# Optimization experiments

Hardware: AMD Instinct MI355X
Metric: run time of the kernel (lower is better)

## Reference

```python
"""Hybrid decoder trunk: DEPTH layers of a Griffin-style parallel-branch hybrid block.

Each layer:
  h = RMSNorm(x)
  z = h @ W_in   (single combined projection; columns partitioned among all branches and the branch gates)
  branch A: chunked causal gMLP spatial gating (chunks of 128, 4 channel groups, lower-triangular 128x128 W_s)
  branch B: conv(4) -> RG-LRU (block-diagonal gates, a_t = sigmoid(L)^(8 r_t)) times GeLU gate branch
  branch C: sliding-window (128) GQA with QK-norm, partial rotary (first 16 of 64 dims, theta 5e5), per-head sinks
  branch D: 4-head cross-attention into 256 memory tokens (QK-norm, no rotary)
  each branch -> D_MODEL via its block of W_branch; merged as sum_b sigmoid(gate_b(h)) * p_b; then W_out; residual add
  x = x + W2 relu(W1 RMSNorm(x))^2   (squared-ReLU MLP, hidden 4*D_MODEL)

Inputs: x (BATCH, SEQ, D_MODEL), mem (BATCH, 256, D_MODEL), per-layer weights stacked on a leading DEPTH axis.
Output: (BATCH, SEQ, D_MODEL).
"""
import jax, jax.numpy as jnp
from jax import lax
import numpy as np

D_MODEL = 1024
BATCH = 2
SEQ = 8192
DEPTH = 4

N_MEM = 256
EPS = 1e-6
N_BRANCH = 4
BRANCH_W = D_MODEL // 2
GM_W = BRANCH_W
GM_GROUPS = 4
GM_CHUNK = 128
LRU_W = BRANCH_W
LRU_BLOCKS = 8
LRU_CONV = 4
LRU_C = 8.0
HEAD_DIM = 64
SWA_HEADS = BRANCH_W // HEAD_DIM
SWA_KV = 2
WINDOW = 128
ROPE_THETA = 500000.0
ROT_DIM = HEAD_DIM // 4
XA_HEADS = 4
XA_DIM = BRANCH_W // XA_HEADS
D_FF = 4 * D_MODEL

IN_SIZES = [2 * GM_W, 2 * LRU_W, SWA_HEADS * HEAD_DIM, SWA_KV * HEAD_DIM, SWA_KV * HEAD_DIM,
            XA_HEADS * XA_DIM, N_BRANCH * D_MODEL]
D_IN = sum(IN_SIZES)
IN_SPLITS = [int(v) for v in np.cumsum(IN_SIZES)[:-1]]


def rmsnorm(x, g):
    xf = x.astype(jnp.float32)
    y = xf * lax.rsqrt(jnp.mean(xf * xf, axis=-1, keepdims=True) + EPS)
    return (y * g.astype(jnp.float32)).astype(x.dtype)


def rope_tables(seq):
    pos = jnp.arange(seq, dtype=jnp.float32)
    inv = ROPE_THETA ** (-jnp.arange(0, ROT_DIM, 2, dtype=jnp.float32) / ROT_DIM)
    ang = pos[:, None] * inv[None, :]
    return jnp.cos(ang), jnp.sin(ang)


def partial_rope(x, cos, sin):
    xf = x.astype(jnp.float32)
    half = ROT_DIM // 2
    x1, x2, xp = xf[..., :half], xf[..., half:ROT_DIM], xf[..., ROT_DIM:]
    c = cos[None, :, None, :]
    s = sin[None, :, None, :]
    out = jnp.concatenate([x1 * c - x2 * s, x2 * c + x1 * s, xp], axis=-1)
    return out.astype(x.dtype)


def gmlp_branch(z, v_gain, ws, bs):
    B, S, _ = z.shape
    z = jax.nn.gelu(z)
    u, v = jnp.split(z, 2, axis=-1)
    v = rmsnorm(v, v_gain)
    nc = S // GM_CHUNK
    v = v.reshape(B, nc, GM_CHUNK, GM_GROUPS, GM_W // GM_GROUPS)
    causal = jnp.tril(jnp.ones((GM_CHUNK, GM_CHUNK), dtype=bool))
    w = jnp.where(causal[None], ws, jnp.zeros_like(ws))
    s = jnp.einsum('gts,bnsgc->bntgc', w, v) + bs.T[:, :, None]
    return u * s.reshape(B, S, GM_W)


def rglru_branch(z, conv_w, conv_b, wr, br, wi, bi, lam):
    B, S, _ = z.shape
    xb, gb = jnp.split(z, 2, axis=-1)
    xp = jnp.pad(xb, ((0, 0), (LRU_CONV - 1, 0), (0, 0)))
    xc = conv_b + xp[:, 0:S] * conv_w[0]
    for k in range(1, LRU_CONV):
        xc = xc + xp[:, k:k + S] * conv_w[k]
    xh = xc.reshape(B, S, LRU_BLOCKS, LRU_W // LRU_BLOCKS)
    r_gate = jax.nn.sigmoid(jnp.einsum('bshi,hij->bshj', xh, wr).reshape(B, S, LRU_W) + br)
    i_gate = jax.nn.sigmoid(jnp.einsum('bshi,hij->bshj', xh, wi).reshape(B, S, LRU_W) + bi)
    log_a = -LRU_C * r_gate.astype(jnp.float32) * jax.nn.softplus(-lam.astype(jnp.float32))
    a = jnp.exp(log_a)
    mult = jnp.sqrt(-jnp.expm1(2.0 * log_a))
    b_in = xc.astype(jnp.float32) * i_gate.astype(jnp.float32) * mult

    def combine(lhs, rhs):
        a1, b1 = lhs
        a2, b2 = rhs
        return a1 * a2, a2 * b1 + b2

    _, h = lax.associative_scan(combine, (a, b_in), axis=1)
    return jax.nn.gelu(gb) * h.astype(gb.dtype)


def swa_branch(q, k, v, q_gain, k_gain, sinks, cos, sin):
    B, S, _ = q.shape
    G = SWA_HEADS // SWA_KV
    nb = S // WINDOW
    q = partial_rope(rmsnorm(q.reshape(B, S, SWA_HEADS, HEAD_DIM), q_gain), cos, sin)
    k = partial_rope(rmsnorm(k.reshape(B, S, SWA_KV, HEAD_DIM), k_gain), cos, sin)
    v = v.reshape(B, S, SWA_KV, HEAD_DIM)
    qb = q.reshape(B, nb, WINDOW, SWA_KV, G, HEAD_DIM)
    kb = k.reshape(B, nb, WINDOW, SWA_KV, HEAD_DIM)
    vb = v.reshape(B, nb, WINDOW, SWA_KV, HEAD_DIM)
    pad = ((0, 0), (1, 0), (0, 0), (0, 0), (0, 0))
    kk = jnp.concatenate([jnp.pad(kb, pad)[:, :-1], kb], axis=2)
    vv = jnp.concatenate([jnp.pad(vb, pad)[:, :-1], vb], axis=2)
    scores = jnp.einsum('bnikgd,bnjkd->bnkgij', qb, kk).astype(jnp.float32) * (HEAD_DIM ** -0.5)
    qi = jnp.arange(WINDOW)[:, None]
    kj = jnp.arange(2 * WINDOW)[None, :]
    diff = qi + WINDOW - kj
    band = (diff >= 0) & (diff < WINDOW)
    first_ok = (jnp.arange(nb)[:, None, None] > 0) | (kj[None] >= WINDOW)
    valid = band[None] & first_ok
    scores = jnp.where(valid[None, :, None, None], scores, -jnp.inf)
    sink = sinks.astype(jnp.float32).reshape(SWA_KV, G)[None, None, :, :, None, None]
    m = jnp.maximum(jnp.max(scores, axis=-1, keepdims=True), sink)
    p = jnp.exp(scores - m)
    p = p / (jnp.sum(p, axis=-1, keepdims=True) + jnp.exp(sink - m))
    o = jnp.einsum('bnkgij,bnjkd->bnikgd', p.astype(vv.dtype), vv)
    return o.reshape(B, S, SWA_HEADS * HEAD_DIM)


def cross_branch(q, mem_n, w_kv, q_gain, k_gain):
    B, S, _ = q.shape
    M = mem_n.shape[1]
    q = rmsnorm(q.reshape(B, S, XA_HEADS, XA_DIM), q_gain)
    k, v = jnp.split(mem_n @ w_kv, 2, axis=-1)
    k = rmsnorm(k.reshape(B, M, XA_HEADS, XA_DIM), k_gain)
    v = v.reshape(B, M, XA_HEADS, XA_DIM)
    s = jnp.einsum('bshd,bmhd->bhsm', q, k).astype(jnp.float32) * (XA_DIM ** -0.5)
    p = jax.nn.softmax(s, axis=-1)
    o = jnp.einsum('bhsm,bmhd->bshd', p.astype(v.dtype), v)
    return o.reshape(B, S, XA_HEADS * XA_DIM)


def setup_inputs(seed: int = 0) -> dict:
    key = jax.random.key(seed)
    ks = jax.random.split(key, 32)
    f32 = jnp.float32
    nrm = lambda k, shape, scale: jax.random.normal(k, shape, f32) * scale
    gain = lambda k, shape: 1.0 + 0.01 * jax.random.normal(k, shape, f32)
    L = DEPTH
    a_c = jax.random.uniform(ks[12], (L, LRU_W), f32, 0.9, 0.999)
    a0 = a_c ** (1.0 / LRU_C)
    lam = jnp.log(a0) - jnp.log1p(-a0)
    return {
        "x": nrm(ks[0], (BATCH, SEQ, D_MODEL), 1.0),
        "mem": nrm(ks[1], (BATCH, N_MEM, D_MODEL), 1.0),
        "norm_mix": gain(ks[2], (L, D_MODEL)),
        "norm_mem": gain(ks[3], (L, D_MODEL)),
        "norm_mlp": gain(ks[4], (L, D_MODEL)),
        "w_in": nrm(ks[5], (L, D_MODEL, D_IN), D_MODEL ** -0.5),
        "b_gate": nrm(ks[6], (L, N_BRANCH, D_MODEL), 0.01),
        "gm_v_gain": gain(ks[7], (L, GM_W)),
        "gm_ws": nrm(ks[8], (L, GM_GROUPS, GM_CHUNK, GM_CHUNK), GM_CHUNK ** -0.5),
        "gm_bs": gain(ks[9], (L, GM_GROUPS, GM_CHUNK)),
        "lru_conv_w": nrm(ks[10], (L, LRU_CONV, LRU_W), LRU_CONV ** -0.5),
        "lru_conv_b": nrm(ks[11], (L, LRU_W), 0.01),
        "lru_wr": nrm(ks[13], (L, LRU_BLOCKS, LRU_W // LRU_BLOCKS, LRU_W // LRU_BLOCKS), (LRU_W // LRU_BLOCKS) ** -0.5),
        "lru_br": nrm(ks[14], (L, LRU_W), 0.01),
        "lru_wi": nrm(ks[15], (L, LRU_BLOCKS, LRU_W // LRU_BLOCKS, LRU_W // LRU_BLOCKS), (LRU_W // LRU_BLOCKS) ** -0.5),
        "lru_bi": nrm(ks[16], (L, LRU_W), 0.01),
        "lru_lambda": lam,
        "swa_q_gain": gain(ks[17], (L, HEAD_DIM)),
        "swa_k_gain": gain(ks[18], (L, HEAD_DIM)),
        "swa_sinks": nrm(ks[19], (L, SWA_HEADS), 0.5),
        "w_mem_kv": nrm(ks[20], (L, D_MODEL, 2 * XA_HEADS * XA_DIM), D_MODEL ** -0.5),
        "xa_q_gain": gain(ks[21], (L, XA_DIM)),
        "xa_k_gain": gain(ks[22], (L, XA_DIM)),
        "w_branch": nrm(ks[23], (L, N_BRANCH, BRANCH_W, D_MODEL), BRANCH_W ** -0.5),
        "w_out": nrm(ks[24], (L, D_MODEL, D_MODEL), D_MODEL ** -0.5),
        "w_ff1": nrm(ks[25], (L, D_MODEL, D_FF), D_MODEL ** -0.5),
        "w_ff2": nrm(ks[26], (L, D_FF, D_MODEL), D_FF ** -0.5),
    }


def reference(x, mem, norm_mix, norm_mem, norm_mlp, w_in, b_gate, gm_v_gain, gm_ws, gm_bs,
              lru_conv_w, lru_conv_b, lru_wr, lru_br, lru_wi, lru_bi, lru_lambda,
              swa_q_gain, swa_k_gain, swa_sinks, w_mem_kv, xa_q_gain, xa_k_gain,
              w_branch, w_out, w_ff1, w_ff2):
    B, S, D = x.shape
    cos, sin = rope_tables(S)
    for l in range(DEPTH):
        h = rmsnorm(x, norm_mix[l])
        z = h @ w_in[l]
        z_gm, z_lru, q_s, k_s, v_s, q_x, z_gate = jnp.split(z, IN_SPLITS, axis=-1)
        mem_n = rmsnorm(mem, norm_mem[l])
        o_gm = gmlp_branch(z_gm, gm_v_gain[l], gm_ws[l], gm_bs[l])
        o_lru = rglru_branch(z_lru, lru_conv_w[l], lru_conv_b[l], lru_wr[l], lru_br[l],
                             lru_wi[l], lru_bi[l], lru_lambda[l])
        o_swa = swa_branch(q_s, k_s, v_s, swa_q_gain[l], swa_k_gain[l], swa_sinks[l], cos, sin)
        o_xa = cross_branch(q_x, mem_n, w_mem_kv[l], xa_q_gain[l], xa_k_gain[l])
        o = jnp.stack([o_gm, o_lru, o_swa, o_xa], axis=2)
        p = jnp.einsum('bsnc,ncd->bsnd', o, w_branch[l])
        g = jax.nn.sigmoid(z_gate.reshape(B, S, N_BRANCH, D) + b_gate[l])
        x = x + jnp.sum(g * p, axis=2) @ w_out[l]
        h = rmsnorm(x, norm_mlp[l])
        x = x + jnp.square(jax.nn.relu(h @ w_ff1[l])) @ w_ff2[l]
    return x
```

## Files before the change

kernel.hip:

```cpp
#include <hip/hip_runtime.h>
#include <hip/hip_cooperative_groups.h>
#include <cstdio>
#include <cstdint>
namespace cg = cooperative_groups;

#define LAS __attribute__((address_space(3)))
#define GAS __attribute__((address_space(1)))
typedef unsigned short bf16_t;
typedef short bf16x8 __attribute__((ext_vector_type(8)));
typedef float f32x4 __attribute__((ext_vector_type(4)));
typedef unsigned u32x4 __attribute__((ext_vector_type(4)));
typedef unsigned u32x2 __attribute__((ext_vector_type(2)));

constexpr int M = 16384, D = 1024, DIN = 7424, NZA = 3328, NZG = 4096, FF = 4096, DEPTH = 4, NO = 2048;
constexpr float EPS = 1e-6f;
constexpr size_t MiB = 1u << 20;
constexpr size_t WS_CTL = 0, CTL_ZERO_BYTES = 64 * 1024;
constexpr size_t WS_WIN = 2 * MiB, WS_WBR = 17 * MiB, WS_WOUT = 21 * MiB, WS_WFF1 = 23 * MiB, WS_WFF2 = 31 * MiB, WS_WKV = 39 * MiB;
constexpr size_t WS_MEMN = 47 * MiB, WS_MEMKV = 48 * MiB, WS_SSQ = 52 * MiB, WS_CARRY = 53 * MiB, WS_XB = 54 * MiB;
constexpr size_t WS_ZA = 86 * MiB, WS_S = 86 * MiB, WS_MB = 150 * MiB, WS_ZG = 190 * MiB, WS_O = 318 * MiB, WS_LY = 382 * MiB, WS_LP = 414 * MiB, WS_MEMK = 446 * MiB, WS_MEMVT = 448 * MiB, WS_END = 450 * MiB;
static_assert(WS_ZA + (size_t)M * NZA * 2 <= WS_ZG && WS_MB + (size_t)M * D * 2 <= WS_ZG && WS_WIN + (size_t)DIN * D * 2 <= WS_WBR, "ws map");

constexpr int LDS_BYTES = 147456, MISC_OFF = LDS_BYTES - 256;

__device__ __forceinline__ float bf2f(bf16_t h) { return __uint_as_float((unsigned)h << 16); }
__device__ __forceinline__ unsigned f2bf(float f) { unsigned u = __float_as_uint(f); return (u + 0x7fffu + ((u >> 16) & 1u)) >> 16; }
__device__ __forceinline__ unsigned pk2(float lo, float hi) { return f2bf(lo) | (f2bf(hi) << 16); }
__device__ __forceinline__ unsigned cvt_pk_bf16(float lo, float hi) { unsigned r; asm volatile("v_cvt_pk_bf16_f32 %0, %1, %2" : "=v"(r) : "v"(lo), "v"(hi)); return r; }
#define UNPACK8(VV, f, o) do { (f)[(o) + 0] = __uint_as_float((VV)[0] << 16); (f)[(o) + 1] = __uint_as_float((VV)[0] & 0xffff0000u); (f)[(o) + 2] = __uint_as_float((VV)[1] << 16); (f)[(o) + 3] = __uint_as_float((VV)[1] & 0xffff0000u); \
    (f)[(o) + 4] = __uint_as_float((VV)[2] << 16); (f)[(o) + 5] = __uint_as_float((VV)[2] & 0xffff0000u); (f)[(o) + 6] = __uint_as_float((VV)[3] << 16); (f)[(o) + 7] = __uint_as_float((VV)[3] & 0xffff0000u); } while (0)
#define PACK8(f, o) ((u32x4){pk2((f)[(o) + 0], (f)[(o) + 1]), pk2((f)[(o) + 2], (f)[(o) + 3]), pk2((f)[(o) + 4], (f)[(o) + 5]), pk2((f)[(o) + 6], (f)[(o) + 7])})
__device__ __forceinline__ float gelu_t(float x) { const float u = 0.7978845608028654f * (x + 0.044715f * x * x * x); return x / (1.f + __expf(-2.f * u)); }
__device__ __forceinline__ float sigmoid_f(float x) { return 1.f / (1.f + __expf(-x)); }
__device__ __forceinline__ float row_rstd(const float* ssq, int row) {
    const f32x4* p = (const f32x4*)(ssq + (size_t)row * 16);
    const f32x4 a = p[0], b = p[1], c = p[2], d = p[3];
    const float s = (((a.x + a.y) + (a.z + a.w)) + ((b.x + b.y) + (b.z + b.w))) + (((c.x + c.y) + (c.z + c.w)) + ((d.x + d.y) + (d.z + d.w)));
    return rsqrtf(s * (1.f / 1024.f) + EPS);
}
#define LDS_WAIT() asm volatile("s_waitcnt lgkmcnt(0)" ::: "memory")
__device__ __forceinline__ int opaque_tid() { int t = threadIdx.x; asm volatile("" : "+v"(t)); return t; }

namespace pg8 {
constexpr int BM = 256, BK = 64, HALF = 128, HTB = HALF * BK * 2, STAGE_BYTES = 8 * HTB, NXCD = 8, WGM = 8;
__host__ __device__ __forceinline__ int lds_byte(int r, int c) { const int st = (r >> 4) * 2 + (c >> 5), rr = r & 15, cc = c & 31, ob = rr * 64 + cc * 2; return st * 1024 + (ob ^ (((ob >> 9) & 1) << 5)); }
__host__ __device__ __forceinline__ void stage_rc(int b, int& R, int& C) { const int st = b / 1024, sb = b % 1024, swz = sb ^ (((sb >> 9) & 1) << 5); R = (st >> 1) * 16 + swz / 64; C = (st & 1) * 32 + (swz % 64) / 2; }
__host__ __device__ __forceinline__ int perm32(int rho) { const int n = rho >> 4, i = rho & 15; return 8 * (i >> 2) + 4 * n + (i & 3); }

// ... 15 lines not shown
};
struct SchedMerge {
    SchedStd t;
    __device__ bool next(int i, Unit& u) const { if (!t.tile((long)(i >> 2) * t.G + t.c, u)) return false; u.b = i & 3; return true; }
    __device__ size_t aoff(const Unit& u) const { return (size_t)u.pm * t.as + (size_t)u.b * 1024; }
    __device__ size_t boff(const Unit& u) const { return (size_t)u.pn * t.bs + (size_t)u.b * 1024; }
};
struct SchedKV {
    int c;
    __device__ bool next(int i, Unit& u) const { if (i > 0 || c >= 32) return false; u.b = c >> 3; u.pm = (c & 7) >> 2; u.pn = c & 3; return true; }
    __device__ size_t aoff(const Unit& u) const { return (size_t)u.pm * 256 * 1024 * 2; }
    __device__ size_t boff(const Unit& u) const { return ((size_t)u.b * 1024 + (size_t)u.pn * 256) * 1024 * 2; }
};

struct EpiZ {
    static constexpr bool PERM = true;
    bf16_t* za; bf16_t* zg; const float* ssq; const float* bgate;
    __device__ __forceinline__ void operator()(const f32x4 (&acc)[2][2][4][2], const Unit& u, int wr, int wc, int fr, int fq) const {
        const int row0 = u.pm * BM + wr * 64 + fr, pn = u.pn;
        bf16_t* base; int ldc, colt, mode;
        if (pn < 13) { base = za; ldc = NZA; colt = pn * 256; mode = (pn < 4 || pn == 6 || pn == 7) ? 1 : 0; }
        else { base = zg; ldc = NZG; colt = (pn - 13) * 256; mode = 2; }
        const int col0 = colt + wc * 32 + 8 * fq;
        f32x4 bv[2][2];
#pragma unroll
        for (int bj = 0; bj < 2; ++bj)
#pragma unroll
            for (int n = 0; n < 2; ++n) bv[bj][n] = (mode == 2) ? *(const f32x4*)(bgate + col0 + bj * HALF + 4 * n) : (f32x4){0.f, 0.f, 0.f, 0.f};
#pragma unroll
        for (int ai = 0; ai < 2; ++ai)
#pragma unroll
// ... 7 lines not shown
#pragma unroll
                        for (int e = 0; e < 4; ++e) { v0[e] = gelu_t(v0[e]); v1[e] = gelu_t(v1[e]); }
                    } else if (mode == 2) {
                        v0 = v0 + bv[bj][0]; v1 = v1 + bv[bj][1];
#pragma unroll
                        for (int e = 0; e < 4; ++e) { v0[e] = sigmoid_f(v0[e]); v1[e] = sigmoid_f(v1[e]); }
                    }
                    u32x4 w; w.x = cvt_pk_bf16(v0[0], v0[1]); w.y = cvt_pk_bf16(v0[2], v0[3]); w.z = cvt_pk_bf16(v1[0], v1[1]); w.w = cvt_pk_bf16(v1[2], v1[3]);
                    *(u32x4*)(rowp + bj * HALF) = w;
                }
                asm volatile("" ::: "memory");
            }
    }
};
struct EpiFF1 {
    static constexpr bool PERM = true;
    bf16_t* f; const float* ssq;
    __device__ __forceinline__ void operator()(const f32x4 (&acc)[2][2][4][2], const Unit& u, int wr, int wc, int fr, int fq) const {
        const int row0 = u.pm * BM + wr * 64 + fr, col0 = u.pn * BM + wc * 32 + 8 * fq;
#pragma unroll
        for (int ai = 0; ai < 2; ++ai)
#pragma unroll
            for (int m = 0; m < 4; ++m) {
                const int row = row0 + ai * HALF + m * 16; const float rs = row_rstd(ssq, row);
                bf16_t* rowp = f + (size_t)row * FF + col0;
#pragma unroll
                for (int bj = 0; bj < 2; ++bj) {
                    f32x4 v0 = acc[ai][bj][m][0] * rs, v1 = acc[ai][bj][m][1] * rs;
#pragma unroll
                    for (int e = 0; e < 4; ++e) { const float a = fmaxf(v0[e], 0.f), b = fmaxf(v1[e], 0.f); v0[e] = a * a; v1[e] = b * b; }
                    u32x4 w; w.x = cvt_pk_bf16(v0[0], v0[1]); w.y = cvt_pk_bf16(v0[2], v0[3]); w.z = cvt_pk_bf16(v1[0], v1[1]); w.w = cvt_pk_bf16(v1[2], v1[3]);
                    *(u32x4*)(rowp + bj * HALF) = w;
                }
                asm volatile("" ::: "memory");
            }
    }
};
struct EpiRes {
    static constexpr bool PERM = true;
    float* x; bf16_t* xb; float* ssq;
    __device__ __forceinline__ void operator()(const f32x4 (&acc)[2][2][4][2], const Unit& u, int wr, int wc, int fr, int fq) const {
        const int row0 = u.pm * BM + wr * 64 + fr, col0 = u.pn * BM + wc * 32 + 8 * fq;
#pragma unroll
        for (int ai = 0; ai < 2; ++ai)
#pragma unroll
            for (int m = 0; m < 4; ++m) {
                const int row = row0 + ai * HALF + m * 16; float ss = 0.f;
#pragma unroll
                for (int bj = 0; bj < 2; ++bj) {
                    float* xp = x + (size_t)row * D + col0 + bj * HALF;
                    const f32x4 v0 = *(const f32x4*)xp + acc[ai][bj][m][0], v1 = *(const f32x4*)(xp + 4) + acc[ai][bj][m][1];
                    *(f32x4*)xp = v0; *(f32x4*)(xp + 4) = v1;
                    ss += (v0[0] * v0[0] + v0[1] * v0[1]) + (v0[2] * v0[2] + v0[3] * v0[3]) + (v1[0] * v1[0] + v1[1] * v1[1]) + (v1[2] * v1[2] + v1[3] * v1[3]);
                    u32x4 w; w.x = cvt_pk_bf16(v0[0], v0[1]); w.y = cvt_pk_bf16(v0[2], v0[3]); w.z = cvt_pk_bf16(v1[0], v1[1]); w.w = cvt_pk_bf16(v1[2], v1[3]);
                    *(u32x4*)(xb + (size_t)row * D + col0 + bj * HALF) = w;
                }
                ss += __shfl_xor(ss, 16); ss += __shfl_xor(ss, 32);
                if (fq == 0) ssq[(size_t)row * 16 + u.pn * 4 + wc] = ss;
                asm volatile("" ::: "memory");
            }
    }
};
struct EpiMerge {
    static constexpr bool PERM = true;
    const bf16_t* zg; float* S; bf16_t* mb;
    __device__ __forceinline__ void operator()(const f32x4 (&acc)[2][2][4][2], const Unit& u, int wr, int wc, int fr, int fq) const {
        const int row0 = u.pm * BM + wr * 64 + fr, col0 = u.pn * BM + wc * 32 + 8 * fq, b = u.b;
#pragma unroll
        for (int ai = 0; ai < 2; ++ai)
#pragma unroll
            for (int m = 0; m < 4; ++m) {
                const int row = row0 + ai * HALF + m * 16;
#pragma unroll
                for (int bj = 0; bj < 2; ++bj) {
                    const int col = col0 + bj * HALF;
                    const u32x4 gw = *(const u32x4*)(zg + (size_t)row * NZG + b * 1024 + col);
                    float g[8]; UNPACK8(gw, g, 0);
                    f32x4 v0 = acc[ai][bj][m][0], v1 = acc[ai][bj][m][1];
#pragma unroll
                    for (int e = 0; e < 4; ++e) { v0[e] *= g[e]; v1[e] *= g[4 + e]; }
                    float* sp = S + (size_t)row * D + col;
                    if (b > 0) { v0 = v0 + *(const f32x4*)sp; v1 = v1 + *(const f32x4*)(sp + 4); }
                    if (b < 3) { *(f32x4*)sp = v0; *(f32x4*)(sp + 4) = v1; }
                    else { u32x4 w; w.x = cvt_pk_bf16(v0[0], v0[1]); w.y = cvt_pk_bf16(v0[2], v0[3]); w.z = cvt_pk_bf16(v1[0], v1[1]); w.w = cvt_pk_bf16(v1[2], v1[3]);
                        *(u32x4*)(mb + (size_t)row * D + col) = w; }
                }
                asm volatile("" ::: "memory");
            }
    }
};
struct EpiKV {
    static constexpr bool PERM = true;
    bf16_t* out;
    __device__ __forceinline__ void operator()(const f32x4 (&acc)[2][2][4][2], const Unit& u, int wr, int wc, int fr, int fq) const {
        const int row0 = u.pm * BM + wr * 64 + fr, col0 = u.pn * BM + wc * 32 + 8 * fq;
        bf16_t* base = out + (size_t)u.b * 512 * 1024;
#pragma unroll
        for (int ai = 0; ai < 2; ++ai)
#pragma unroll
            for (int m = 0; m < 4; ++m) {
                const int row = row0 + ai * HALF + m * 16;
#pragma unroll
                for (int bj = 0; bj < 2; ++bj) {
                    const f32x4 v0 = acc[ai][bj][m][0], v1 = acc[ai][bj][m][1];
                    u32x4 w; w.x = cvt_pk_bf16(v0[0], v0[1]); w.y = cvt_pk_bf16(v0[2], v0[3]); w.z = cvt_pk_bf16(v1[0], v1[1]); w.w = cvt_pk_bf16(v1[2], v1[3]);
                    *(u32x4*)(base + (size_t)row * 1024 + col0 + bj * HALF) = w;
                }
// ... 51 lines not shown
        for (int t = 0; t < nt; t += 2) {
            const bool last = (t == nt - 2);
            const char* a1 = cA + (size_t)(t + 1) * kstep;
            const char* a2 = last ? nA : cA + (size_t)(t + 2) * kstep; const char* b2 = last ? nB : cB + (size_t)(t + 2) * kstep;
            const char* a3 = a2 + kstep; const char* b3 = b2 + kstep;
            PG8_LDB(B0, 0, 0); PG8_LDB(B1, 0, 1); PG8_SCHED; PG8_LDA(At, 0, 0); PG8_STAGE(PG8_SA(1, 1), a1 + hstepA, voffA);
            PG8_WAIT_V(8); PG8_WAIT_L(0); PG8_BAR; PG8_MMA(0, 0, At, B0); PG8_MMA(0, 1, At, B1); PG8_BAR; PG8_SCHED;
            PG8_LDA(At, 0, 1); PG8_STAGE(PG8_SB(0, 0), b2, voffB); PG8_STAGE(PG8_SB(0, 1), b2 + hstepB, voffB); PG8_STAGE(PG8_SA(0, 0), a2, voffA);
            PG8_WAIT_V(8); PG8_WAIT_L(0); PG8_BAR; PG8_MMA(1, 0, At, B0); PG8_MMA(1, 1, At, B1); PG8_BAR; PG8_SCHED;
            PG8_LDB(B0, 1, 0); PG8_LDB(B1, 1, 1); PG8_SCHED; PG8_LDA(At, 1, 0); PG8_STAGE(PG8_SA(0, 1), a2 + hstepA, voffA);
            PG8_WAIT_V(8); PG8_WAIT_L(0); PG8_BAR; PG8_MMA(0, 0, At, B0); PG8_MMA(0, 1, At, B1); PG8_BAR; PG8_SCHED;
            PG8_LDA(At, 1, 1); PG8_STAGE(PG8_SB(1, 0), b3, voffB); PG8_STAGE(PG8_SB(1, 1), b3 + hstepB, voffB); PG8_STAGE(PG8_SA(1, 0), a3, voffA);
            PG8_WAIT_V(8); PG8_WAIT_L(0); PG8_BAR; PG8_MMA(1, 0, At, B0); PG8_MMA(1, 1, At, B1); PG8_BAR; PG8_SCHED;
        }
        if constexpr (ALIGN_EPI) { if (wr == 0) PG8_BAR; }
        E(acc, cur, wr, wc, fr, fq);
        if (!has_next) break;
#pragma unroll
        for (int a = 0; a < 2; ++a)
#pragma unroll
            for (int b = 0; b < 2; ++b)
#pragma unroll
                for (int m = 0; m < 4; ++m)
#pragma unroll
                    for (int n = 0; n < 2; ++n) acc[a][b][m][n] = (f32x4){0.f, 0.f, 0.f, 0.f};
        cur = nxt; cA = nA; cB = nB; ++ui;
        if constexpr (ALIGN_EPI) { if (wr == 1) PG8_BAR; }
    }
    PG8_WAIT_V(0);
    if constexpr (!ALIGN_EPI) { if (wr == 0) PG8_BAR; }
    PG8_BAR;
#undef PG8_SA
// ... 65 lines not shown
            XB_SPIN(xb_ld(&bar[XB_XGEN(b.x)]) == gen, bar);
            __builtin_amdgcn_fence(__ATOMIC_ACQUIRE, "agent");
            asm volatile("s_waitcnt vmcnt(0)" ::: "memory");
        }
    }
    __syncthreads();
}

struct Args { const float* in[27]; float* out; unsigned char* ws; };
enum { I_X = 0, I_MEM, I_NMIX, I_NMEM, I_NMLP, I_WIN, I_BGATE, I_GMVG, I_GMWS, I_GMBS, I_CONVW, I_CONVB, I_WR, I_BR, I_WI, I_BI, I_LAM, I_SQG, I_SKG, I_SINK, I_WKV, I_XQG, I_XKG, I_WBR, I_WOUT, I_WFF1, I_WFF2 };
struct Ctx {
    const float* const* in; float* x;
    bf16_t *wt_in, *wt_br, *wt_out, *wt_ff1, *wt_ff2, *wt_kv, *memn, *memkv, *xb, *za, *zg, *mb, *o;
    float *ssq, *carryA, *carryH, *S, *ly, *lp;
    bf16_t *memK, *memVt;
};

__device__ __forceinline__ void transpose_item(const float* W, int N, bf16_t* WT, int ldk, int koff, const float* gain, LAS float* scr, int item, int lane) {
    const int nblk = N / 32, kb = item / nblk, nb = item % nblk, k0 = 64 * kb, n0 = 32 * nb;
#pragma unroll 8
    for (int i = 0; i < 32; ++i) { const int kk = 2 * i + (lane >> 5); float v = W[(size_t)(k0 + kk) * N + n0 + (lane & 31)]; if (gain) v *= gain[k0 + kk]; scr[kk * 33 + (lane & 31)] = v; }
    LDS_WAIT(); asm volatile("" ::: "memory");
    const int c = lane & 7;
#pragma unroll
    for (int j = 0; j < 4; ++j) { const int n = (lane >> 3) + 8 * j; const LAS float* s = scr + (8 * c) * 33 + n;
        u32x4 o; o.x = pk2(s[0 * 33], s[1 * 33]); o.y = pk2(s[2 * 33], s[3 * 33]); o.z = pk2(s[4 * 33], s[5 * 33]); o.w = pk2(s[6 * 33], s[7 * 33]);
        *(u32x4*)(WT + (size_t)(n0 + n) * ldk + koff + k0 + 8 * c) = o; }
    LDS_WAIT(); asm volatile("" ::: "memory");
}
__device__ __forceinline__ float wave_sum(float v) {
#pragma unroll
    for (int o = 1; o < 64; o <<= 1) v += __shfl_xor(v, o);
    return v;
}
__device__ __forceinline__ void conv_w(const Ctx& C, int which, int l, int item, LAS float* scr, int lane) {
    if (which == 0) transpose_item(C.in[I_WIN] + (size_t)l * D * DIN, DIN, C.wt_in, D, 0, C.in[I_NMIX] + l * D, scr, item, lane);
    else if (which == 1) { const int b = item >> 8; transpose_item(C.in[I_WBR] + (size_t)(l * 4 + b) * 512 * D, D, C.wt_br, 2048, b * 512, nullptr, scr, item & 255, lane); }
    else if (which == 2) transpose_item(C.in[I_WOUT] + (size_t)l * D * D, D, C.wt_out, D, 0, nullptr, scr, item, lane);
    else if (which == 3) transpose_item(C.in[I_WFF1] + (size_t)l * D * FF, FF, C.wt_ff1, D, 0, C.in[I_NMLP] + l * D, scr, item, lane);
    else if (which == 4) transpose_item(C.in[I_WFF2] + (size_t)l * FF * D, D, C.wt_ff2, FF, 0, nullptr, scr, item, lane);
    else transpose_item(C.in[I_WKV] + (size_t)l * D * D, D, C.wt_kv + (size_t)l * D * D, D, 0, C.in[I_NMEM] + l * D, scr, item, lane);
}
constexpr int IT_WIN = 16 * 232, IT_WBR = 1024, IT_WOUT = 512, IT_WFF1 = 2048, IT_WFF2 = 2048, IT_WKV = 512;

#ifndef USE_MFMA_SWA
#define USE_MFMA_SWA 1
#endif
#ifndef USE_MFMA_XA
#define USE_MFMA_XA 1
#endif
#ifndef USE_MFMA_GM
#define USE_MFMA_GM 1
#endif
#ifndef USE_MFMA_LRU
#define USE_MFMA_LRU 1
#endif
#define ROPE_INV(i) ((i) == 0 ? 1.0f : (i) == 1 ? 0.19392274474868576f : (i) == 2 ? 0.03760603093086393f : (i) == 3 ? 0.007292664737217109f : (i) == 4 ? 0.001414213562373095f : (i) == 5 ? 0.0002742481756762073f : (i) == 6 ? 5.318295896944988e-05f : 1.031338537721246e-05f)
#define ROPE16(f, pos) do { _Pragma("unroll") for (int _i = 0; _i < 8; ++_i) { float _s, _c; sincosf((pos) * ROPE_INV(_i), &_s, &_c); const float _x1 = (f)[_i], _x2 = (f)[_i + 8]; (f)[_i] = _x1 * _c - _x2 * _s; (f)[_i + 8] = _x2 * _c + _x1 * _s; } } while (0)

// ... 536 lines not shown
#pragma unroll
        for (int e = 0; e < 4; ++e) { wrT[(j0 + e) * 80 + wi_] = (bf16_t)f2bf(r0[e]); wrT[(j0 + 4 + e) * 80 + wi_] = (bf16_t)f2bf(r1[e]); wiT[(j0 + e) * 80 + wi_] = (bf16_t)f2bf(q0[e]); wiT[(j0 + 4 + e) * 80 + wi_] = (bf16_t)f2bf(q1[e]); }
    }
    __syncthreads();
    {
        bf16x8 xf[2];
#pragma unroll
        for (int ks = 0; ks < 2; ++ks) xf[ks] = *(const LAS bf16x8*)(xcb + (16 * w + fr) * 80 + 32 * ks + 8 * fq);
#pragma unroll
        for (int jb = 0; jb < 4; ++jb) {
            f32x4 ar = (f32x4){0.f, 0.f, 0.f, 0.f}, ai = (f32x4){0.f, 0.f, 0.f, 0.f};
#pragma unroll
            for (int ks = 0; ks < 2; ++ks) { const bf16x8 wf = *(const LAS bf16x8*)(wrT + (jb * 16 + fr) * 80 + 32 * ks + 8 * fq); ar = MFMA16(xf[ks], wf, ar);
                const bf16x8 wf2 = *(const LAS bf16x8*)(wiT + (jb * 16 + fr) * 80 + 32 * ks + 8 * fq); ai = MFMA16(xf[ks], wf2, ai); }
            const int j = jb * 16 + fr, chj = l * 512 + hb * 64 + j;
            const float br = C.in[I_BR][chj], bi = C.in[I_BI][chj], sp = log1pf(expf(-C.in[I_LAM][chj]));
#pragma unroll
            for (int e = 0; e < 4; ++e) { const int t = 16 * w + 4 * fq + e;
                const float r = sigmoid_f(ar[e] + br), ig = sigmoid_f(ai[e] + bi);
                const float loga = -8.f * r * sp; const float a = expf(loga); const float mult = sqrtf(-expm1f(2.f * loga));
                aa[t * 64 + j] = a; bb[t * 64 + j] = xcf[t * 64 + j] * ig * mult; }
        }
    }
    __syncthreads();
    const int j = tid & 63, sg = tid >> 6;
    {
        float hh = 0.f, P = 1.f;
#pragma unroll 4
        for (int k = 0; k < 16; ++k) { const int t = sg * 16 + k; const float a = aa[t * 64 + j]; hh = a * hh + bb[t * 64 + j]; P *= a; aa[t * 64 + j] = P; bb[t * 64 + j] = hh; }
        segA[sg * 64 + j] = P; segH[sg * 64 + j] = hh;
    }
    __syncthreads();
    {
        float Hc = 0.f, Pc = 1.f;
        for (int s2 = 0; s2 < sg; ++s2) { const float a = segA[s2 * 64 + j]; Hc = a * Hc + segH[s2 * 64 + j]; Pc *= a; }
// ... 14 lines not shown
    for (int jn = 0; jn < nb; ++jn) { const size_t idx = (size_t)(b * 64 + jn) * 512 + c; H = C.carryA[idx] * H + C.carryH[idx]; }
    for (int t = 0; t < 64; ++t) { const size_t r = (size_t)(row0 + t); C.o[r * NO + 512 + c] = (bf16_t)f2bf(C.ly[r * 512 + c] + C.lp[r * 512 + c] * H); }
}

__global__ void __launch_bounds__(512, 2) fwd_megakernel(Args args) {
    extern __shared__ __attribute__((aligned(16))) unsigned char lds_raw[];
    LAS unsigned char* lds = (LAS unsigned char*)lds_raw;
    volatile LAS unsigned* MISC = (volatile LAS unsigned*)(lds + MISC_OFF);
    const int tid = threadIdx.x, lane = tid & 63, wave = __builtin_amdgcn_readfirstlane(tid >> 6);
    const int G = gridDim.x, bx = blockIdx.x;
    unsigned char* ws = args.ws;
    Ctx C;
    C.in = args.in; C.x = args.out;
    C.wt_in = (bf16_t*)(ws + WS_WIN); C.wt_br = (bf16_t*)(ws + WS_WBR); C.wt_out = (bf16_t*)(ws + WS_WOUT); C.wt_ff1 = (bf16_t*)(ws + WS_WFF1); C.wt_ff2 = (bf16_t*)(ws + WS_WFF2); C.wt_kv = (bf16_t*)(ws + WS_WKV);
    C.memn = (bf16_t*)(ws + WS_MEMN); C.memkv = (bf16_t*)(ws + WS_MEMKV); C.xb = (bf16_t*)(ws + WS_XB); C.za = (bf16_t*)(ws + WS_ZA); C.zg = (bf16_t*)(ws + WS_ZG); C.mb = (bf16_t*)(ws + WS_MB); C.o = (bf16_t*)(ws + WS_O);
    C.ssq = (float*)(ws + WS_SSQ); C.carryA = (float*)(ws + WS_CARRY); C.carryH = C.carryA + 128 * 512; C.S = (float*)(ws + WS_S); C.ly = (float*)(ws + WS_LY); C.lp = (float*)(ws + WS_LP); C.memK = (bf16_t*)(ws + WS_MEMK); C.memVt = (bf16_t*)(ws + WS_MEMVT);

    if (tid < 64) MISC[tid] = 0u;
    __syncthreads();
    XcdBarrier bar = xcd_barrier_post((unsigned*)(ws + WS_CTL), MISC + 8);
    const int gw = bx * 8 + wave, NGW = G * 8;
    LAS float* scr = (LAS float*)(lds + wave * 16384);

    for (int it = gw; it < IT_WIN + 4 * IT_WKV; it += NGW) {
        if (it < IT_WIN) conv_w(C, 0, 0, it, scr, lane);
        else { const int r = it - IT_WIN; conv_w(C, 5, r / IT_WKV, r % IT_WKV, scr, lane); }
    }
    for (int m = gw; m < M + 512; m += NGW) {
        if (m < M) {
            const f32x4* xr = (const f32x4*)(C.in[I_X] + (size_t)m * D) + lane; f32x4 v[4]; float s = 0.f;
#pragma unroll
// ... 2 lines not shown
            f32x4* xo = (f32x4*)(C.x + (size_t)m * D) + lane; u32x2* bo = (u32x2*)(C.xb + (size_t)m * D) + lane;
#pragma unroll
            for (int jj = 0; jj < 4; ++jj) { xo[64 * jj] = v[jj]; bo[64 * jj] = (u32x2){pk2(v[jj].x, v[jj].y), pk2(v[jj].z, v[jj].w)}; }
            if (lane < 16) C.ssq[(size_t)m * 16 + lane] = (lane == 0) ? s : 0.f;
        } else {
            const int r = m - M;
            const f32x4* xr = (const f32x4*)(C.in[I_MEM] + (size_t)r * D) + lane; f32x4 v[4]; float s = 0.f;
#pragma unroll
            for (int jj = 0; jj < 4; ++jj) { v[jj] = xr[64 * jj]; s += (v[jj].x * v[jj].x + v[jj].y * v[jj].y) + (v[jj].z * v[jj].z + v[jj].w * v[jj].w); }
            s = wave_sum(s); const float rs = rsqrtf(s * (1.f / 1024.f) + EPS);
            u32x2* bo = (u32x2*)(C.memn + (size_t)r * D) + lane;
#pragma unroll
            for (int jj = 0; jj < 4; ++jj) bo[64 * jj] = (u32x2){pk2(v[jj].x * rs, v[jj].y * rs), pk2(v[jj].z * rs, v[jj].w * rs)};
        }
    }
    __syncthreads();
    cg::this_grid().sync();
    xcd_barrier(bar);

    {
#ifndef SKIP_KV
        pg8::Gemm g{C.memn, C.wt_kv}; pg8::SchedKV S{bx}; pg8::EpiKV E{C.memkv};
        pg8::gemm_phase<pg8::EpiKV, pg8::SchedKV, true, D, D, D>(lds, g, S, E);
#endif

    }
    xcd_barrier(bar);
    kvprep_phase(C, gw, NGW, lane);

    for (int l = 0; l < DEPTH; ++l) {
        {
#ifndef SKIP_G1
            pg8::Gemm g{C.xb, C.wt_in}; pg8::SchedStd S; S.init(M, DIN, G, bx, D, D);
            pg8::EpiZ E{C.za, C.zg, C.ssq, C.in[I_BGATE] + (size_t)l * 4 * D};
            pg8::gemm_phase<pg8::EpiZ, pg8::SchedStd, true, D, D, D>(lds, g, S, E);
#endif

        }
        xcd_barrier(bar);
        {
#if USE_MFMA_SWA
            for (int it = bx; it < 256; it += G) swa_item_mfma(lds, C, l, it >> 1, it & 1);
#else
            for (int it = bx; it < 1024; it += G) swa_item(lds, C, l, it >> 3, it & 7);
#endif
#if USE_MFMA_XA
            for (int it = bx; it < 256; it += G) xa_pair_mfma(lds, C, l, it);
#else
            for (int it = bx; it < 512; it += G) xa_item(lds, C, l, it >> 2, it & 3);
#endif
#if USE_MFMA_GM
            for (int it = bx; it < 512; it += G) gm_item_mfma(lds, C, l, it >> 2, it & 3);
#else
            for (int it = bx; it < 512; it += G) gm_item(lds, C, l, it >> 2, it & 3);
#endif
#if USE_MFMA_LRU
            for (int it = bx; it < 1024; it += G) lru_item_mfma(lds, C, l, it >> 3, it & 7);
#else
            for (int it = bx; it < 1024; it += G) lru_item(lds, C, l, it >> 3, it & 7);
#endif
            const int lane_c = opaque_tid() & 63;
            const int NC = IT_WBR + IT_WOUT + IT_WFF1 + IT_WFF2 + (l + 1 < DEPTH ? IT_WIN : 0);
            for (int it = gw; it < NC; it += NGW) {
                int r = it;
                if (r < IT_WBR) { conv_w(C, 1, l, r, scr, lane_c); continue; } r -= IT_WBR;
                if (r < IT_WOUT) { conv_w(C, 2, l, r, scr, lane_c); continue; } r -= IT_WOUT;
                if (r < IT_WFF1) { conv_w(C, 3, l, r, scr, lane_c); continue; } r -= IT_WFF1;
                if (r < IT_WFF2) { conv_w(C, 4, l, r, scr, lane_c); continue; } r -= IT_WFF2;
                conv_w(C, 0, l + 1, r, scr, lane_c);
            }
            __syncthreads();
        }
        xcd_barrier(bar);
        for (int it = bx; it < 256; it += G) fix_item(C, it >> 1, it & 1);
        xcd_barrier(bar);
        {
#ifndef SKIP_G2
            pg8::Gemm g{C.o, C.wt_br}; pg8::SchedMerge S; S.t.init(M, D, G, bx, NO, NO);
            pg8::EpiMerge E{C.zg, C.S, C.mb};
            pg8::gemm_phase<pg8::EpiMerge, pg8::SchedMerge, true, NO, NO, 512>(lds, g, S, E);
#endif

        }
        xcd_barrier(bar);
        {
#ifndef SKIP_G3
            pg8::Gemm g{C.mb, C.wt_out}; pg8::SchedStd S; S.init(M, D, G, bx, D, D);
            pg8::EpiRes E{C.x, C.xb, C.ssq};
            pg8::gemm_phase<pg8::EpiRes, pg8::SchedStd, true, D, D, D>(lds, g, S, E);
#endif

        }
        xcd_barrier(bar);
        {
#ifndef SKIP_G4
            pg8::Gemm g{C.xb, C.wt_ff1}; pg8::SchedStd S; S.init(M, FF, G, bx, D, D);
            pg8::EpiFF1 E{C.zg, C.ssq};
            pg8::gemm_phase<pg8::EpiFF1, pg8::SchedStd, true, D, D, D>(lds, g, S, E);
#endif

        }
        xcd_barrier(bar);
        {
#ifndef SKIP_G5
            pg8::Gemm g{C.zg, C.wt_ff2}; pg8::SchedStd S; S.init(M, D, G, bx, FF, FF);
            pg8::EpiRes E{C.x, C.xb, C.ssq};
            pg8::gemm_phase<pg8::EpiRes, pg8::SchedStd, true, FF, FF, FF>(lds, g, S, E);
#endif

        }
        if (l + 1 < DEPTH) xcd_barrier(bar);
    }
}
// ... 23 lines not shown
```

Measured before the change: 4.461 ms.

## Keep merge GEMM accumulators in registers across branches via gate-ratio rescaling

The branch-merge GEMM stops round-tripping its partial sums through an fp32 scratch buffer. Instead it keeps the accumulators live across the four branch sub-units and rescales them by g_b/g_{b+1}, so that after the last branch the result equals the gated sum. It also precomputes the LRU softplus(-lambda) table once, uses fast rcp/exp/sqrt intrinsics in gelu, sigmoid and the LRU gates, and adds REP_* repetition macros for profiling. The ratio trick clamps gates to 1e-20 and divides by them, which risks precision loss for tiny gate values, and it relies on the scheduler handing the four branch units of a tile to the same block in order.

```diff
diff --git a/kernel.hip b/kernel.hip
--- a/kernel.hip
+++ b/kernel.hip
@@ -18,7 +18,7 @@
 constexpr size_t WS_CTL = 0, CTL_ZERO_BYTES = 64 * 1024;
 constexpr size_t WS_WIN = 2 * MiB, WS_WBR = 17 * MiB, WS_WOUT = 21 * MiB, WS_WFF1 = 23 * MiB, WS_WFF2 = 31 * MiB, WS_WKV = 39 * MiB;
 constexpr size_t WS_MEMN = 47 * MiB, WS_MEMKV = 48 * MiB, WS_SSQ = 52 * MiB, WS_CARRY = 53 * MiB, WS_XB = 54 * MiB;
-constexpr size_t WS_ZA = 86 * MiB, WS_S = 86 * MiB, WS_MB = 150 * MiB, WS_ZG = 190 * MiB, WS_O = 318 * MiB, WS_LY = 382 * MiB, WS_LP = 414 * MiB, WS_MEMK = 446 * MiB, WS_MEMVT = 448 * MiB, WS_END = 450 * MiB;
+constexpr size_t WS_ZA = 86 * MiB, WS_S = 86 * MiB, WS_MB = 150 * MiB, WS_ZG = 190 * MiB, WS_O = 318 * MiB, WS_LY = 382 * MiB, WS_LP = 414 * MiB, WS_MEMK = 446 * MiB, WS_MEMVT = 448 * MiB, WS_SPL = 450 * MiB, WS_END = 451 * MiB;
 static_assert(WS_ZA + (size_t)M * NZA * 2 <= WS_ZG && WS_MB + (size_t)M * D * 2 <= WS_ZG && WS_WIN + (size_t)DIN * D * 2 <= WS_WBR, "ws map");
 
 constexpr int LDS_BYTES = 147456, MISC_OFF = LDS_BYTES - 256;
@@ -30,8 +30,8 @@
 #define UNPACK8(VV, f, o) do { (f)[(o) + 0] = __uint_as_float((VV)[0] << 16); (f)[(o) + 1] = __uint_as_float((VV)[0] & 0xffff0000u); (f)[(o) + 2] = __uint_as_float((VV)[1] << 16); (f)[(o) + 3] = __uint_as_float((VV)[1] & 0xffff0000u); \
     (f)[(o) + 4] = __uint_as_float((VV)[2] << 16); (f)[(o) + 5] = __uint_as_float((VV)[2] & 0xffff0000u); (f)[(o) + 6] = __uint_as_float((VV)[3] << 16); (f)[(o) + 7] = __uint_as_float((VV)[3] & 0xffff0000u); } while (0)
 #define PACK8(f, o) ((u32x4){pk2((f)[(o) + 0], (f)[(o) + 1]), pk2((f)[(o) + 2], (f)[(o) + 3]), pk2((f)[(o) + 4], (f)[(o) + 5]), pk2((f)[(o) + 6], (f)[(o) + 7])})
-__device__ __forceinline__ float gelu_t(float x) { const float u = 0.7978845608028654f * (x + 0.044715f * x * x * x); return x / (1.f + __expf(-2.f * u)); }
-__device__ __forceinline__ float sigmoid_f(float x) { return 1.f / (1.f + __expf(-x)); }
+__device__ __forceinline__ float gelu_t(float x) { const float u = 0.7978845608028654f * (x + 0.044715f * x * x * x); return x * __builtin_amdgcn_rcpf(1.f + __expf(-2.f * u)); }
+__device__ __forceinline__ float sigmoid_f(float x) { return __builtin_amdgcn_rcpf(1.f + __expf(-x)); }
 __device__ __forceinline__ float row_rstd(const float* ssq, int row) {
     const f32x4* p = (const f32x4*)(ssq + (size_t)row * 16);
     const f32x4 a = p[0], b = p[1], c = p[2], d = p[3];
@@ -77,7 +77,7 @@
 };
 
 struct EpiZ {
-    static constexpr bool PERM = true;
+    static constexpr bool PERM = true, KEEPS = false;
     bf16_t* za; bf16_t* zg; const float* ssq; const float* bgate;
     __device__ __forceinline__ void operator()(const f32x4 (&acc)[2][2][4][2], const Unit& u, int wr, int wc, int fr, int fq) const {
         const int row0 = u.pm * BM + wr * 64 + fr, pn = u.pn;
@@ -115,7 +115,7 @@
     }
 };
 struct EpiFF1 {
-    static constexpr bool PERM = true;
+    static constexpr bool PERM = true, KEEPS = false;
     bf16_t* f; const float* ssq;
     __device__ __forceinline__ void operator()(const f32x4 (&acc)[2][2][4][2], const Unit& u, int wr, int wc, int fr, int fq) const {
         const int row0 = u.pm * BM + wr * 64 + fr, col0 = u.pn * BM + wc * 32 + 8 * fq;
@@ -138,7 +138,7 @@
     }
 };
 struct EpiRes {
-    static constexpr bool PERM = true;
+    static constexpr bool PERM = true, KEEPS = false;
     float* x; bf16_t* xb; float* ssq;
     __device__ __forceinline__ void operator()(const f32x4 (&acc)[2][2][4][2], const Unit& u, int wr, int wc, int fr, int fq) const {
         const int row0 = u.pm * BM + wr * 64 + fr, col0 = u.pn * BM + wc * 32 + 8 * fq;
@@ -163,9 +163,9 @@
     }
 };
 struct EpiMerge {
-    static constexpr bool PERM = true;
-    const bf16_t* zg; float* S; bf16_t* mb;
-    __device__ __forceinline__ void operator()(const f32x4 (&acc)[2][2][4][2], const Unit& u, int wr, int wc, int fr, int fq) const {
+    static constexpr bool PERM = true, KEEPS = true;
+    const bf16_t* zg; bf16_t* mb;
+    __device__ __forceinline__ bool merge(f32x4 (&acc)[2][2][4][2], const Unit& u, int wr, int wc, int fr, int fq) const {
         const int row0 = u.pm * BM + wr * 64 + fr, col0 = u.pn * BM + wc * 32 + 8 * fq, b = u.b;
 #pragma unroll
         for (int ai = 0; ai < 2; ++ai)
@@ -177,21 +177,27 @@
                     const int col = col0 + bj * HALF;
                     const u32x4 gw = *(const u32x4*)(zg + (size_t)row * NZG + b * 1024 + col);
                     float g[8]; UNPACK8(gw, g, 0);
-                    f32x4 v0 = acc[ai][bj][m][0], v1 = acc[ai][bj][m][1];
-#pragma unroll
-                    for (int e = 0; e < 4; ++e) { v0[e] *= g[e]; v1[e] *= g[4 + e]; }
-                    float* sp = S + (size_t)row * D + col;
-                    if (b > 0) { v0 = v0 + *(const f32x4*)sp; v1 = v1 + *(const f32x4*)(sp + 4); }
-                    if (b < 3) { *(f32x4*)sp = v0; *(f32x4*)(sp + 4) = v1; }
-                    else { u32x4 w; w.x = cvt_pk_bf16(v0[0], v0[1]); w.y = cvt_pk_bf16(v0[2], v0[3]); w.z = cvt_pk_bf16(v1[0], v1[1]); w.w = cvt_pk_bf16(v1[2], v1[3]);
+#pragma unroll
+                    for (int e = 0; e < 8; ++e) g[e] = fmaxf(g[e], 1e-20f);
+                    if (b < 3) {
+                        const u32x4 gn = *(const u32x4*)(zg + (size_t)row * NZG + (b + 1) * 1024 + col);
+                        float h[8]; UNPACK8(gn, h, 0);
+#pragma unroll
+                        for (int e = 0; e < 8; ++e) g[e] *= __builtin_amdgcn_rcpf(fmaxf(h[e], 1e-20f));
+                    }
+#pragma unroll
+                    for (int e = 0; e < 4; ++e) { acc[ai][bj][m][0][e] *= g[e]; acc[ai][bj][m][1][e] *= g[4 + e]; }
+                    if (b == 3) { const f32x4 v0 = acc[ai][bj][m][0], v1 = acc[ai][bj][m][1];
+                        u32x4 w; w.x = cvt_pk_bf16(v0[0], v0[1]); w.y = cvt_pk_bf16(v0[2], v0[3]); w.z = cvt_pk_bf16(v1[0], v1[1]); w.w = cvt_pk_bf16(v1[2], v1[3]);
                         *(u32x4*)(mb + (size_t)row * D + col) = w; }
                 }
                 asm volatile("" ::: "memory");
             }
+        return b < 3;
     }
 };
 struct EpiKV {
-    static constexpr bool PERM = true;
+    static constexpr bool PERM = true, KEEPS = false;
     bf16_t* out;
     __device__ __forceinline__ void operator()(const f32x4 (&acc)[2][2][4][2], const Unit& u, int wr, int wc, int fr, int fq) const {
         const int row0 = u.pm * BM + wr * 64 + fr, col0 = u.pn * BM + wc * 32 + 8 * fq;
@@ -273,8 +279,10 @@
             PG8_WAIT_V(8); PG8_WAIT_L(0); PG8_BAR; PG8_MMA(1, 0, At, B0); PG8_MMA(1, 1, At, B1); PG8_BAR; PG8_SCHED;
         }
         if constexpr (ALIGN_EPI) { if (wr == 0) PG8_BAR; }
-        E(acc, cur, wr, wc, fr, fq);
+        bool keep = false;
+        if constexpr (Epi::KEEPS) keep = E.merge(acc, cur, wr, wc, fr, fq); else E(acc, cur, wr, wc, fr, fq);
         if (!has_next) break;
+        if (!keep)
 #pragma unroll
         for (int a = 0; a < 2; ++a)
 #pragma unroll
@@ -370,6 +378,7 @@
     bf16_t *wt_in, *wt_br, *wt_out, *wt_ff1, *wt_ff2, *wt_kv, *memn, *memkv, *xb, *za, *zg, *mb, *o;
     float *ssq, *carryA, *carryH, *S, *ly, *lp;
     bf16_t *memK, *memVt;
+    float* spl;
 };
 
 __device__ __forceinline__ void transpose_item(const float* W, int N, bf16_t* WT, int ldk, int koff, const float* gain, LAS float* scr, int item, int lane) {
@@ -399,6 +408,36 @@
 }
 constexpr int IT_WIN = 16 * 232, IT_WBR = 1024, IT_WOUT = 512, IT_WFF1 = 2048, IT_WFF2 = 2048, IT_WKV = 512;
 
+#ifndef REP_SWA
+#define REP_SWA 1
+#endif
+#ifndef REP_XA
+#define REP_XA 1
+#endif
+#ifndef REP_GM
+#define REP_GM 1
+#endif
+#ifndef REP_LRU
+#define REP_LRU 1
+#endif
+#ifndef REP_CONV
+#define REP_CONV 1
+#endif
+#ifndef REP_FIX
+#define REP_FIX 1
+#endif
+#ifndef REP_G1
+#define REP_G1 1
+#endif
+#ifndef REP_G2
+#define REP_G2 1
+#endif
+#ifndef REP_G4
+#define REP_G4 1
+#endif
+#ifndef REP_BAR
+#define REP_BAR 1
+#endif
 #ifndef USE_MFMA_SWA
 #define USE_MFMA_SWA 1
 #endif
@@ -965,11 +1004,11 @@
             for (int ks = 0; ks < 2; ++ks) { const bf16x8 wf = *(const LAS bf16x8*)(wrT + (jb * 16 + fr) * 80 + 32 * ks + 8 * fq); ar = MFMA16(xf[ks], wf, ar);
                 const bf16x8 wf2 = *(const LAS bf16x8*)(wiT + (jb * 16 + fr) * 80 + 32 * ks + 8 * fq); ai = MFMA16(xf[ks], wf2, ai); }
             const int j = jb * 16 + fr, chj = l * 512 + hb * 64 + j;
-            const float br = C.in[I_BR][chj], bi = C.in[I_BI][chj], sp = log1pf(expf(-C.in[I_LAM][chj]));
+            const float br = C.in[I_BR][chj], bi = C.in[I_BI][chj], sp8 = -8.f * C.spl[chj];
 #pragma unroll
             for (int e = 0; e < 4; ++e) { const int t = 16 * w + 4 * fq + e;
                 const float r = sigmoid_f(ar[e] + br), ig = sigmoid_f(ai[e] + bi);
-                const float loga = -8.f * r * sp; const float a = expf(loga); const float mult = sqrtf(-expm1f(2.f * loga));
+                const float a = __expf(r * sp8); const float mult = __builtin_amdgcn_sqrtf(fmaxf(1.f - a * a, 0.f));
                 aa[t * 64 + j] = a; bb[t * 64 + j] = xcf[t * 64 + j] * ig * mult; }
         }
     }
@@ -1014,7 +1053,7 @@
     C.in = args.in; C.x = args.out;
     C.wt_in = (bf16_t*)(ws + WS_WIN); C.wt_br = (bf16_t*)(ws + WS_WBR); C.wt_out = (bf16_t*)(ws + WS_WOUT); C.wt_ff1 = (bf16_t*)(ws + WS_WFF1); C.wt_ff2 = (bf16_t*)(ws + WS_WFF2); C.wt_kv = (bf16_t*)(ws + WS_WKV);
     C.memn = (bf16_t*)(ws + WS_MEMN); C.memkv = (bf16_t*)(ws + WS_MEMKV); C.xb = (bf16_t*)(ws + WS_XB); C.za = (bf16_t*)(ws + WS_ZA); C.zg = (bf16_t*)(ws + WS_ZG); C.mb = (bf16_t*)(ws + WS_MB); C.o = (bf16_t*)(ws + WS_O);
-    C.ssq = (float*)(ws + WS_SSQ); C.carryA = (float*)(ws + WS_CARRY); C.carryH = C.carryA + 128 * 512; C.S = (float*)(ws + WS_S); C.ly = (float*)(ws + WS_LY); C.lp = (float*)(ws + WS_LP); C.memK = (bf16_t*)(ws + WS_MEMK); C.memVt = (bf16_t*)(ws + WS_MEMVT);
+    C.ssq = (float*)(ws + WS_SSQ); C.carryA = (float*)(ws + WS_CARRY); C.carryH = C.carryA + 128 * 512; C.S = (float*)(ws + WS_S); C.ly = (float*)(ws + WS_LY); C.lp = (float*)(ws + WS_LP); C.memK = (bf16_t*)(ws + WS_MEMK); C.memVt = (bf16_t*)(ws + WS_MEMVT); C.spl = (float*)(ws + WS_SPL);
 
     if (tid < 64) MISC[tid] = 0u;
     __syncthreads();
@@ -1047,6 +1086,7 @@
             for (int jj = 0; jj < 4; ++jj) bo[64 * jj] = (u32x2){pk2(v[jj].x * rs, v[jj].y * rs), pk2(v[jj].z * rs, v[jj].w * rs)};
         }
     }
+    { const int gt = bx * 512 + tid; if (gt < DEPTH * 512) C.spl[gt] = log1pf(expf(-C.in[I_LAM][gt])); }
     __syncthreads();
     cg::this_grid().sync();
     xcd_barrier(bar);
@@ -1066,35 +1106,35 @@
 #ifndef SKIP_G1
             pg8::Gemm g{C.xb, C.wt_in}; pg8::SchedStd S; S.init(M, DIN, G, bx, D, D);
             pg8::EpiZ E{C.za, C.zg, C.ssq, C.in[I_BGATE] + (size_t)l * 4 * D};
-            pg8::gemm_phase<pg8::EpiZ, pg8::SchedStd, true, D, D, D>(lds, g, S, E);
+            for (int rep = 0; rep < REP_G1; ++rep) pg8::gemm_phase<pg8::EpiZ, pg8::SchedStd, true, D, D, D>(lds, g, S, E);
 #endif
 
         }
         xcd_barrier(bar);
         {
 #if USE_MFMA_SWA
-            for (int it = bx; it < 256; it += G) swa_item_mfma(lds, C, l, it >> 1, it & 1);
+            for (int rep = 0; rep < REP_SWA; ++rep) for (int it = bx; it < 256; it += G) swa_item_mfma(lds, C, l, it >> 1, it & 1);
 #else
             for (int it = bx; it < 1024; it += G) swa_item(lds, C, l, it >> 3, it & 7);
 #endif
 #if USE_MFMA_XA
-            for (int it = bx; it < 256; it += G) xa_pair_mfma(lds, C, l, it);
+            for (int rep = 0; rep < REP_XA; ++rep) for (int it = bx; it < 256; it += G) xa_pair_mfma(lds, C, l, it);
 #else
             for (int it = bx; it < 512; it += G) xa_item(lds, C, l, it >> 2, it & 3);
 #endif
 #if USE_MFMA_GM
-            for (int it = bx; it < 512; it += G) gm_item_mfma(lds, C, l, it >> 2, it & 3);
+            for (int rep = 0; rep < REP_GM; ++rep) for (int it = bx; it < 512; it += G) gm_item_mfma(lds, C, l, it >> 2, it & 3);
 #else
             for (int it = bx; it < 512; it += G) gm_item(lds, C, l, it >> 2, it & 3);
 #endif
 #if USE_MFMA_LRU
-            for (int it = bx; it < 1024; it += G) lru_item_mfma(lds, C, l, it >> 3, it & 7);
+            for (int rep = 0; rep < REP_LRU; ++rep) for (int it = bx; it < 1024; it += G) lru_item_mfma(lds, C, l, it >> 3, it & 7);
 #else
             for (int it = bx; it < 1024; it += G) lru_item(lds, C, l, it >> 3, it & 7);
 #endif
             const int lane_c = opaque_tid() & 63;
             const int NC = IT_WBR + IT_WOUT + IT_WFF1 + IT_WFF2 + (l + 1 < DEPTH ? IT_WIN : 0);
-            for (int it = gw; it < NC; it += NGW) {
+            for (int rep = 0; rep < REP_CONV; ++rep) for (int it = gw; it < NC; it += NGW) {
                 int r = it;
                 if (r < IT_WBR) { conv_w(C, 1, l, r, scr, lane_c); continue; } r -= IT_WBR;
                 if (r < IT_WOUT) { conv_w(C, 2, l, r, scr, lane_c); continue; } r -= IT_WOUT;
@@ -1105,13 +1145,13 @@
             __syncthreads();
         }
         xcd_barrier(bar);
-        for (int it = bx; it < 256; it += G) fix_item(C, it >> 1, it & 1);
-        xcd_barrier(bar);
+        for (int rep = 0; rep < REP_FIX; ++rep) for (int it = bx; it < 256; it += G) fix_item(C, it >> 1, it & 1);
+        for (int rep = 0; rep < REP_BAR; ++rep) xcd_barrier(bar);
         {
 #ifndef SKIP_G2
             pg8::Gemm g{C.o, C.wt_br}; pg8::SchedMerge S; S.t.init(M, D, G, bx, NO, NO);
-            pg8::EpiMerge E{C.zg, C.S, C.mb};
-            pg8::gemm_phase<pg8::EpiMerge, pg8::SchedMerge, true, NO, NO, 512>(lds, g, S, E);
+            pg8::EpiMerge E{C.zg, C.mb};
+            for (int rep = 0; rep < REP_G2; ++rep) pg8::gemm_phase<pg8::EpiMerge, pg8::SchedMerge, true, NO, NO, 512>(lds, g, S, E);
 #endif
 
         }
@@ -1129,7 +1169,7 @@
 #ifndef SKIP_G4
             pg8::Gemm g{C.xb, C.wt_ff1}; pg8::SchedStd S; S.init(M, FF, G, bx, D, D);
             pg8::EpiFF1 E{C.zg, C.ssq};
-            pg8::gemm_phase<pg8::EpiFF1, pg8::SchedStd, true, D, D, D>(lds, g, S, E);
+            for (int rep = 0; rep < REP_G4; ++rep) pg8::gemm_phase<pg8::EpiFF1, pg8::SchedStd, true, D, D, D>(lds, g, S, E);
 #endif
 
         }
```

Result: faster. 4.112 ms (-7.8%).
